# Optimization experiments

Measured on AMD Instinct MI355X. Metric: run time of the kernel, lower is better.

Reference implementation:

```python
"""Hybrid macaron decoder trunk with parallel head-group token mixing.

Each of DEPTH layers computes
  x = x + 1/2 * SwiGLU_1(RMSNorm(x))
  x = x + W_out . concat[ A(.), B(.), C(.) ]  applied to  RMSNorm(x) @ W_in
  x = x + 1/2 * SwiGLU_2(RMSNorm(x))
and the trunk ends with one RMSNorm.
  A: chunked causal spatial gating unit (gMLP): u * (tril(W_s) v + b), chunks of 128
  B: Conformer convolution module: GLU -> causal depthwise conv (31) -> LayerNorm -> swish
     (its closing pointwise projection is the B row-block of W_out)
  C: multi-scale causal mean pooling minus identity (PoolFormer), windows 2/4/8/16,
     per-group linear map and per-channel scale
Input  x: (BATCH, SEQ, D_MODEL) float32
Output y: (BATCH, SEQ, D_MODEL)
"""
import jax, jax.numpy as jnp
from jax import lax

D_MODEL = 1024
BATCH = 4
SEQ = 4096
DEPTH = 2

D_MIX = D_MODEL
HEAD_DIM = 64
SGU_DIM = 3 * D_MIX // 8
SGU_HEADS = SGU_DIM // HEAD_DIM
CONV_DIM = 3 * D_MIX // 8
POOL_DIM = D_MIX - SGU_DIM - CONV_DIM
POOL_WINDOWS = (2, 4, 8, 16)
POOL_GROUPS = len(POOL_WINDOWS)
POOL_GROUP_DIM = POOL_DIM // POOL_GROUPS
CHUNK = 128
CONV_WIDTH = 31
D_IN = 2 * SGU_DIM + 2 * CONV_DIM + POOL_DIM
D_FF = 2816
FFN_RESIDUAL_WEIGHT = 0.5
EPS = 1e-6


def rms_norm(x, g):
    xf = x.astype(jnp.float32)
    y = xf * lax.rsqrt(jnp.mean(xf * xf, axis=-1, keepdims=True) + EPS)
    return (y * g.astype(jnp.float32)).astype(x.dtype)


def layer_norm(x, g, b):
    xf = x.astype(jnp.float32)
    mu = jnp.mean(xf, axis=-1, keepdims=True)
    xc = xf - mu
    var = jnp.mean(xc * xc, axis=-1, keepdims=True)
    y = xc * lax.rsqrt(var + EPS) * g.astype(jnp.float32) + b.astype(jnp.float32)
    return y.astype(x.dtype)


def swiglu_ffn(h, w_gate, w_up, w_down):
    return (jax.nn.silu(h @ w_gate) * (h @ w_up)) @ w_down


def spatial_gating(u, v, ln_g, ln_b, w_s, b_s):
    bsz, t_len, _ = v.shape
    v = layer_norm(v, ln_g, ln_b)
    causal = jnp.tril(jnp.ones((CHUNK, CHUNK), dtype=bool))
    w = jnp.where(causal[None], w_s, jnp.zeros_like(w_s))
    vc = v.reshape(bsz, t_len // CHUNK, CHUNK, SGU_HEADS, HEAD_DIM)
    mixed = jnp.einsum('hpq,bnqhc->bnphc', w, vc) + b_s.T[None, None, :, :, None]
    return u * mixed.reshape(bsz, t_len, SGU_DIM)


def conformer_conv(val, gate, conv_w, conv_b, ln_g, ln_b):
    h = val * jax.nn.sigmoid(gate)
    h = lax.conv_general_dilated(
        h, conv_w[:, None, :].astype(h.dtype), window_strides=(1,),
        padding=((CONV_WIDTH - 1, 0),),
        dimension_numbers=('NWC', 'WIO', 'NWC'),
        feature_group_count=CONV_DIM) + conv_b
    h = layer_norm(h, ln_g, ln_b)
    return jax.nn.silu(h)


def multiscale_pool(p, pool_w, pool_scale):
    bsz, t_len, _ = p.shape
    pg = p.reshape(bsz, t_len, POOL_GROUPS, POOL_GROUP_DIM)
    csum = jnp.cumsum(pg.astype(jnp.float32), axis=1)
    pos = jnp.arange(1, t_len + 1, dtype=jnp.float32)
    means = []
    for g, w in enumerate(POOL_WINDOWS):
        cg = csum[:, :, g]
        lagged = jnp.pad(cg, ((0, 0), (w, 0), (0, 0)))[:, :t_len]
        count = jnp.minimum(pos, jnp.float32(w))[None, :, None]
        means.append((cg - lagged) / count)
    pooled = jnp.stack(means, axis=2).astype(p.dtype) - pg
    mixed = jnp.einsum('btgc,gcd->btgd', pooled, pool_w).reshape(bsz, t_len, POOL_DIM)
    return mixed * pool_scale


def hybrid_mixer(h, w_in, sgu_ln_g, sgu_ln_b, w_spatial, b_spatial,
                 conv_w, conv_b, conv_ln_g, conv_ln_b, pool_w, pool_scale, w_out):
    z = h @ w_in
    s1 = SGU_DIM
    s2 = 2 * SGU_DIM
    s3 = s2 + CONV_DIM
    s4 = s3 + CONV_DIM
    a_u, a_v, b_val, b_gate, c_in = z[..., :s1], z[..., s1:s2], z[..., s2:s3], z[..., s3:s4], z[..., s4:]
    a = spatial_gating(jax.nn.gelu(a_u, approximate=False), jax.nn.gelu(a_v, approximate=False),
                       sgu_ln_g, sgu_ln_b, w_spatial, b_spatial)
    b = conformer_conv(b_val, b_gate, conv_w, conv_b, conv_ln_g, conv_ln_b)
    c = multiscale_pool(c_in, pool_w, pool_scale)
    return jnp.concatenate([a, b, c], axis=-1) @ w_out


def setup_inputs(seed: int = 0) -> dict:
    key = jax.random.key(seed)
    ks = jax.random.split(key, 24)
    f32 = jnp.float32

    def nrm(k, shape, scale):
        return jax.random.normal(k, shape, f32) * scale

    L, D, F = DEPTH, D_MODEL, D_FF
    return {
        "x": jax.random.normal(ks[0], (BATCH, SEQ, D), f32),
        "ffn1_norm": 1.0 + nrm(ks[1], (L, D), 0.02),
        "ffn1_w_gate": nrm(ks[2], (L, D, F), D ** -0.5),
        "ffn1_w_up": nrm(ks[3], (L, D, F), D ** -0.5),
        "ffn1_w_down": nrm(ks[4], (L, F, D), F ** -0.5),
        "mix_norm": 1.0 + nrm(ks[5], (L, D), 0.02),
        "w_in": nrm(ks[6], (L, D, D_IN), D ** -0.5),
        "sgu_ln_g": 1.0 + nrm(ks[7], (L, SGU_DIM), 0.02),
        "sgu_ln_b": nrm(ks[8], (L, SGU_DIM), 0.02),
        "w_spatial": nrm(ks[9], (L, SGU_HEADS, CHUNK, CHUNK), CHUNK ** -0.5),
        "b_spatial": 1.0 + nrm(ks[10], (L, SGU_HEADS, CHUNK), 0.02),
        "conv_w": nrm(ks[11], (L, CONV_WIDTH, CONV_DIM), CONV_WIDTH ** -0.5),
        "conv_b": nrm(ks[12], (L, CONV_DIM), 0.02),
        "conv_ln_g": 1.0 + nrm(ks[13], (L, CONV_DIM), 0.02),
        "conv_ln_b": nrm(ks[14], (L, CONV_DIM), 0.02),
        "pool_w": nrm(ks[15], (L, POOL_GROUPS, POOL_GROUP_DIM, POOL_GROUP_DIM), POOL_GROUP_DIM ** -0.5),
        "pool_scale": 1.0 + nrm(ks[16], (L, POOL_DIM), 0.1),
        "w_out": nrm(ks[17], (L, D_MIX, D), D_MIX ** -0.5),
        "ffn2_norm": 1.0 + nrm(ks[18], (L, D), 0.02),
        "ffn2_w_gate": nrm(ks[19], (L, D, F), D ** -0.5),
        "ffn2_w_up": nrm(ks[20], (L, D, F), D ** -0.5),
        "ffn2_w_down": nrm(ks[21], (L, F, D), F ** -0.5),
        "final_norm": 1.0 + nrm(ks[22], (D,), 0.02),
    }


def reference(x, ffn1_norm, ffn1_w_gate, ffn1_w_up, ffn1_w_down, mix_norm, w_in,
              sgu_ln_g, sgu_ln_b, w_spatial, b_spatial, conv_w, conv_b, conv_ln_g, conv_ln_b,
              pool_w, pool_scale, w_out, ffn2_norm, ffn2_w_gate, ffn2_w_up, ffn2_w_down,
              final_norm):
    for l in range(DEPTH):
        x = x + FFN_RESIDUAL_WEIGHT * swiglu_ffn(rms_norm(x, ffn1_norm[l]),
                                                 ffn1_w_gate[l], ffn1_w_up[l], ffn1_w_down[l])
        x = x + hybrid_mixer(rms_norm(x, mix_norm[l]), w_in[l],
                             sgu_ln_g[l], sgu_ln_b[l], w_spatial[l], b_spatial[l],
                             conv_w[l], conv_b[l], conv_ln_g[l], conv_ln_b[l],
                             pool_w[l], pool_scale[l], w_out[l])
        x = x + FFN_RESIDUAL_WEIGHT * swiglu_ffn(rms_norm(x, ffn2_norm[l]),
                                                 ffn2_w_gate[l], ffn2_w_up[l], ffn2_w_down[l])
    return rms_norm(x, final_norm)
```

## Files before the change

kernel.hip:

```cpp
#include <hip/hip_runtime.h>
#include <hip/hip_cooperative_groups.h>
#include <cstdio>
#include <cstdint>
namespace cg = cooperative_groups;
namespace pg8 {
#define PG8_LAS __attribute__((address_space(3)))
typedef unsigned short bf16_t;
typedef short bf16x8 __attribute__((ext_vector_type(8)));
typedef float f32x4 __attribute__((ext_vector_type(4)));
typedef unsigned u32x4 __attribute__((ext_vector_type(4)));
constexpr int BM = 256, BK = 64, HALF = 128, HTB = HALF * BK * 2  , STAGE_BYTES = 8 * HTB, NXCD = 8, WGM = 8;

__host__ __device__ __forceinline__ int lds_byte(int r, int c) { const int st = (r >> 4) * 2 + (c >> 5), rr = r & 15, cc = c & 31, ob = rr * 64 + cc * 2; return st * 1024 + (ob ^ (((ob >> 9) & 1) << 5)); }
__host__ __device__ __forceinline__ void stage_rc(int b, int& R, int& C) { const int st = b / 1024, sb = b % 1024, swz = sb ^ (((sb >> 9) & 1) << 5); R = (st >> 1) * 16 + swz / 64; C = (st & 1) * 32 + (swz % 64) / 2; }
__host__ __device__ __forceinline__ int perm32(int rho) { const int n = rho >> 4, i = rho & 15; return 8 * (i >> 2) + 4 * n + (i & 3); }

struct Unit { int pm, pn; };
struct Gemm { const bf16_t* A; const bf16_t* Bt; int M, N, K; };

struct StaticOrder {
    int nM, nN, nwg, G, c;
    __host__ __device__ void init(int M, int N, int G_, int c_) { nM = M / BM; nN = N / BM; nwg = nM * nN; G = G_; c = c_; }
    __host__ __device__ bool next(int i, Unit& u) const {
        const long L = (long)i * G + c; if (L >= nwg) return false;
// ... 196 lines not shown
            PG8_WAIT_V(6); PG8_BAR; PG8_MMA(1, 1, At, B1); PG8_BAR;
            }
        }
        if constexpr (ALIGN_EPI) { if (wr == 0) PG8_BAR; }
        if constexpr (!Epi::AFTER_DRAIN) { E(acc, cur, wr, wc, fr, fq); S.done(cur); }
        if (!has_next) break;
#pragma unroll
        for (int a = 0; a < 2; ++a)
#pragma unroll
            for (int b = 0; b < 2; ++b)
#pragma unroll
                for (int m = 0; m < 4; ++m)
#pragma unroll
                    for (int n = 0; n < 2; ++n) acc[a][b][m][n] = (f32x4){0.f, 0.f, 0.f, 0.f};
        cur = nxt; cA = nA; cB = nB; ++ui;
        if constexpr (ALIGN_EPI) { if (wr == 1) PG8_BAR; }
    }
    PG8_WAIT_V(0);
    if constexpr (!ALIGN_EPI) { if (wr == 0) PG8_BAR; }
    PG8_BAR;
    if constexpr (Epi::AFTER_DRAIN) { E.fused(acc, cur, wr, wc, fr, fq, lds, wid, lane); S.done(cur); }
#undef PG8_SA
#undef PG8_SB
#undef PG8_STAGE
#undef PG8_LDA
#undef PG8_LDB
#undef PG8_MMA
#undef PG8_WAIT_V
#undef PG8_WAIT_L
#undef PG8_BAR
#undef PG8_SCHED
}
}

#ifndef MK_PER_PHASE
#define MK_PER_PHASE 0
#endif
#ifndef MK_PROBE
#define MK_PROBE 0
#endif
#define LAS __attribute__((address_space(3)))
using pg8::bf16_t; using pg8::f32x4; using pg8::u32x4; using pg8::bf16x8;
typedef unsigned u32x2 __attribute__((ext_vector_type(2)));

constexpr int M = 16384, SEQ = 4096, D = 1024, FF = 2816, DIN = 1792, NLAYER = 2;
constexpr int ZLD = 1408;
constexpr float EPS = 1e-6f;
constexpr int NPHASE = 16;
constexpr size_t MiB = 1u << 20;
constexpr size_t WS_SSQ = 1 * MiB, WS_W = 2 * MiB, WS_XB = 80 * MiB, WS_H = 112 * MiB, WS_Z = 112 * MiB, WS_Y = 156 * MiB;
constexpr size_t W_GU1 = 0, W_D1 = 11534336, W_IN = 17301504, W_OUT = 20971520, W_GU2 = 23068672, W_D2 = 34603008, W_LAYER = 40370176;
static_assert(WS_W + 2 * W_LAYER <= WS_XB && WS_Z + (size_t)M * ZLD * 2 <= WS_Y && WS_Y + (size_t)M * D * 2 <= WS_H + (size_t)M * FF * 2 && WS_H + (size_t)M * FF * 2 <= 256 * MiB, "ws map");
constexpr int LDS_BYTES = 147456;
constexpr int VT_LD = 136, PW_LD = 72;
constexpr int L_VT = 0, L_CW = 52224, L_PW = L_CW + 32 * 384 * 4;
static_assert(L_PW + 4 * 64 * PW_LD * 2 <= LDS_BYTES, "lds map");

__device__ __forceinline__ unsigned f2bf(float f) { unsigned u = __builtin_bit_cast(unsigned, f); return (u + 0x7fffu + ((u >> 16) & 1u)) >> 16; }
__device__ __forceinline__ unsigned pk2(float lo, float hi) { return f2bf(lo) | (f2bf(hi) << 16); }
__device__ __forceinline__ float bf_lo(unsigned w) { return __uint_as_float(w << 16); }
__device__ __forceinline__ float bf_hi(unsigned w) { return __uint_as_float(w & 0xffff0000u); }
__device__ __forceinline__ float wave_sum(float v) {
#pragma unroll
    for (int o = 1; o < 64; o <<= 1) v += __shfl_xor(v, o);
    return v;
}
__device__ __forceinline__ void ld6(const bf16_t* p, float (&v)[6]) {
    const unsigned* q = (const unsigned*)p; const unsigned a = q[0], b = q[1], c = q[2];
    v[0] = bf_lo(a); v[1] = bf_hi(a); v[2] = bf_lo(b); v[3] = bf_hi(b); v[4] = bf_lo(c); v[5] = bf_hi(c);
}

__device__ __forceinline__ int dst_row(int mode, int c) {
    if (mode == 0) return c;
    if (mode == 1) return 256 * (c >> 7) + (c & 127);
    if (mode == 2) return 256 * (c >> 7) + 128 + (c & 127);
    if (c < 768 || c >= 1536) return c;
    if (c < 1152) { const int j = c - 768; return 768 + 256 * (j >> 7) + (j & 127); }
    { const int j = c - 1152; return 768 + 256 * (j >> 7) + 128 + (j & 127); }
}
__device__ __forceinline__ void p0_transpose_item(const float* W, int K, int N, bf16_t* WT, int mode, const float* gk, LAS float* scr, int item, int lane) {
    const int nblk = N / 32, kb = item / nblk, nb = item % nblk, k0 = 64 * kb, n0 = 32 * nb;
#pragma unroll 8
    for (int i = 0; i < 32; ++i) { const int kk = 2 * i + (lane >> 5); float w = W[(size_t)(k0 + kk) * N + n0 + (lane & 31)]; if (gk) w *= gk[k0 + kk]; scr[kk * 33 + (lane & 31)] = w; }
    asm volatile("s_waitcnt lgkmcnt(0)" ::: "memory");
    const int c = lane & 7; const int dr0 = dst_row(mode, n0);
#pragma unroll
    for (int j = 0; j < 4; ++j) { const int n = (lane >> 3) + 8 * j; const LAS float* s = scr + (8 * c) * 33 + n;
        u32x4 o; o.x = pk2(s[0 * 33], s[1 * 33]); o.y = pk2(s[2 * 33], s[3 * 33]); o.z = pk2(s[4 * 33], s[5 * 33]); o.w = pk2(s[6 * 33], s[7 * 33]);
        *(u32x4*)(WT + (size_t)(dr0 + n) * K + k0 + 8 * c) = o; }
    asm volatile("s_waitcnt lgkmcnt(0)" ::: "memory");
}

#define XB_TMO      128
#define XB_XCNT(j)  (256  + 64 * (j))
#define XB_XSUB(j)  (1280 + 64 * (j))
#define XB_XGEN(j)  (2304 + 64 * (j))
#define XB_TOP      3328
#define XB_TOPGEN   3392
#define XCD_BAR_WORDS 3456
#define XB_SPIN_CAP (1u << 18)

__device__ __forceinline__ unsigned xb_ld(unsigned* p)              { return __hip_atomic_load(p, __ATOMIC_RELAXED, __HIP_MEMORY_SCOPE_AGENT); }
__device__ __forceinline__ unsigned xb_add(unsigned* p, unsigned v) { return __hip_atomic_fetch_add(p, v, __ATOMIC_RELAXED, __HIP_MEMORY_SCOPE_AGENT); }
__device__ __forceinline__ unsigned xb_xcc_id() { return (unsigned)__builtin_amdgcn_s_getreg((3 << 11) | 20) & 0xFu; }
#define XB_SPIN(cond, bar) do { unsigned _sp = 0; while (cond) { __builtin_amdgcn_s_sleep(1); \
    if ((++_sp & 255u) == 0u) { if (xb_ld(&(bar)[XB_TMO])) break; if (_sp > XB_SPIN_CAP) { atomicAdd(&(bar)[XB_TMO], 1u); break; } } } } while (0)

struct XcdBarrier {
    unsigned* bar; unsigned x;
    volatile LAS unsigned* st;
};

__device__ __forceinline__ XcdBarrier xcd_barrier_post(unsigned* bar, volatile LAS unsigned* st) {
    XcdBarrier b; b.bar = bar; b.x = xb_xcc_id(); b.st = st;
    if (threadIdx.x == 0) (void)xb_add(&bar[XB_XCNT(b.x)], 1u);
    return b;
}
__device__ __forceinline__ void xcd_barrier_complete(unsigned* bar, unsigned x, unsigned& nloc, unsigned& nx) {
    const unsigned G = gridDim.x * gridDim.y * gridDim.z;
    unsigned sum, cnt, mine, sp = 0u;
    for (;;) {
        sum = 0u; cnt = 0u; mine = 0u;
#pragma unroll
        for (unsigned j = 0; j < 16; ++j) { const unsigned c = xb_ld(&bar[XB_XCNT(j)]); sum += c; cnt += (c > 0u) ? 1u : 0u; mine = (j == x) ? c : mine; }
        if (sum == G) break;
        __builtin_amdgcn_s_sleep(1);
        if ((++sp & 255u) == 0u) { if (xb_ld(&bar[XB_TMO])) break; if (sp > XB_SPIN_CAP) { atomicAdd(&bar[XB_TMO], 1u); break; } }
    }
    nloc = mine > 0u ? mine : 1u; nx = cnt > 0u ? cnt : 1u;
}

__device__ __forceinline__ void xcd_barrier(const XcdBarrier& b) {
    asm volatile("s_waitcnt vmcnt(0)" ::: "memory");
    __syncthreads();
    if (threadIdx.x == 0) {
        unsigned* bar = b.bar;
        __builtin_amdgcn_s_waitcnt(0);
        unsigned nloc = b.st[0], nx = b.st[1];
        if (nloc == 0u) { xcd_barrier_complete(bar, b.x, nloc, nx); b.st[0] = nloc; b.st[1] = nx; }
        const unsigned old = xb_add(&bar[XB_XSUB(b.x)], 1u);
        const unsigned gen = old / nloc;
        if (old + 1u == (gen + 1u) * nloc) {
            __builtin_amdgcn_fence(__ATOMIC_RELEASE, "agent");
            asm volatile("s_waitcnt vmcnt(0)" ::: "memory");
            const unsigned og = xb_add(&bar[XB_TOP], 1u);
            const unsigned tg = og / nx;
            if (og + 1u == (tg + 1u) * nx) xb_add(&bar[XB_TOPGEN], 1u);
            else XB_SPIN(xb_ld(&bar[XB_TOPGEN]) == tg, bar);
            __builtin_amdgcn_fence(__ATOMIC_ACQUIRE, "agent");
            xb_add(&bar[XB_XGEN(b.x)], 1u);
            asm volatile("s_waitcnt vmcnt(0)" ::: "memory");
        } else {
            XB_SPIN(xb_ld(&bar[XB_XGEN(b.x)]) == gen, bar);
            __builtin_amdgcn_fence(__ATOMIC_ACQUIRE, "agent");
            asm volatile("s_waitcnt vmcnt(0)" ::: "memory");
        }
    }
    __syncthreads();
}

struct Args { const float* in[23]; float* out; unsigned char* ws; int ph_lo, ph_hi; };

__device__ __forceinline__ void prologue_phase(const Args& args, LAS unsigned char* lds, int lane, int wave, int G, int bx) {
    unsigned char* ws = args.ws;
    LAS float* scr = (LAS float*)(lds + wave * 16384);
    const int gw = bx * 8 + wave, NGW = G * 8;
    constexpr int I_G = (D / 64) * (FF / 32), I_D = (FF / 64) * (D / 32), I_IN = (D / 64) * (DIN / 32), I_OUT = (D / 64) * (D / 32);
    constexpr int I_LAYER = 4 * I_G + 2 * I_D + I_IN + I_OUT;
    for (int it = gw; it < NLAYER * I_LAYER; it += NGW) {
        const int l = it / I_LAYER; int r = it % I_LAYER;
        unsigned char* wl = ws + WS_W + (size_t)l * W_LAYER;
        const size_t oG = (size_t)l * D * FF, oD = (size_t)l * FF * D;
        if (r < I_G) { p0_transpose_item(args.in[2] + oG, D, FF, (bf16_t*)(wl + W_GU1), 1, args.in[1] + l * D, scr, r, lane); continue; } r -= I_G;
        if (r < I_G) { p0_transpose_item(args.in[3] + oG, D, FF, (bf16_t*)(wl + W_GU1), 2, args.in[1] + l * D, scr, r, lane); continue; } r -= I_G;
        if (r < I_D) { p0_transpose_item(args.in[4] + oD, FF, D, (bf16_t*)(wl + W_D1), 0, nullptr, scr, r, lane); continue; } r -= I_D;
        if (r < I_IN) { p0_transpose_item(args.in[6] + (size_t)l * D * DIN, D, DIN, (bf16_t*)(wl + W_IN), 3, args.in[5] + l * D, scr, r, lane); continue; } r -= I_IN;
        if (r < I_OUT) { p0_transpose_item(args.in[17] + (size_t)l * D * D, D, D, (bf16_t*)(wl + W_OUT), 0, nullptr, scr, r, lane); continue; } r -= I_OUT;
        if (r < I_G) { p0_transpose_item(args.in[19] + oG, D, FF, (bf16_t*)(wl + W_GU2), 1, args.in[18] + l * D, scr, r, lane); continue; } r -= I_G;
        if (r < I_G) { p0_transpose_item(args.in[20] + oG, D, FF, (bf16_t*)(wl + W_GU2), 2, args.in[18] + l * D, scr, r, lane); continue; } r -= I_G;
        p0_transpose_item(args.in[21] + oD, FF, D, (bf16_t*)(wl + W_D2), 0, nullptr, scr, r, lane);
    }
    const float* x = args.in[0]; bf16_t* xb = (bf16_t*)(ws + WS_XB); float* ssq = (float*)(ws + WS_SSQ);
    for (int m = gw; m < M; m += NGW) {
        const f32x4* xr = (const f32x4*)(x + (size_t)m * D) + lane;
        f32x4 v[4]; float s = 0.f;
#pragma unroll
        for (int j = 0; j < 4; ++j) { v[j] = xr[64 * j]; s += (v[j][0] * v[j][0] + v[j][1] * v[j][1]) + (v[j][2] * v[j][2] + v[j][3] * v[j][3]); }
        s = wave_sum(s);
        u32x2* o8 = (u32x2*)(xb + (size_t)m * D) + lane;
#pragma unroll
        for (int j = 0; j < 4; ++j) { u32x2 o; o.x = pk2(v[j][0], v[j][1]); o.y = pk2(v[j][2], v[j][3]); o8[64 * j] = o; }
        if (lane < 16) ssq[(size_t)m * 16 + lane] = (lane == 0) ? s : 0.f;
    }
}

__device__ __forceinline__ void final_phase(const Args& args, int lane, int wave, int G, int bx) {
    const float* ssq = (const float*)(args.ws + WS_SSQ); const float* g = args.in[22]; float* out = args.out;
    const int gw = bx * 8 + wave, NGW = G * 8;
    f32x4 gv[4];
#pragma unroll
    for (int j = 0; j < 4; ++j) gv[j] = ((const f32x4*)g)[lane + 64 * j];
    for (int m = gw; m < M; m += NGW) {
        float s = (lane < 16) ? ssq[(size_t)m * 16 + lane] : 0.f;
        s = wave_sum(s);
        const float rs = 1.0f / sqrtf(s * (1.0f / D) + EPS);
        f32x4* xr = (f32x4*)(out + (size_t)m * D) + lane;
#pragma unroll
        for (int j = 0; j < 4; ++j) { f32x4 v = xr[64 * j]; v = v * rs * gv[j]; xr[64 * j] = v; }
    }
}

__device__ __forceinline__ void mixer_phase(LAS unsigned char* lds, const bf16_t* Z, bf16_t* Y,
        const float* sgu_g, const float* sgu_b, const float* wsp, const float* bsp,
        const float* cw, const float* cbias, const float* cln_g, const float* cln_b,
        const float* pw, const float* ps, int tid, int lane, int wave, int G, int bx) {
    LAS bf16_t* VT = (LAS bf16_t*)(lds + L_VT);
    LAS float* CW = (LAS float*)(lds + L_CW);
    LAS bf16_t* PW = (LAS bf16_t*)(lds + L_PW);
    const int fr = lane & 15, kq = lane >> 4;
    for (int unit = bx; unit < 256; unit += G) {
        const int chunk = unit >> 1, half = unit & 1;
        const int cb0 = chunk * 128;
        __syncthreads();
        for (int i = tid; i < 32 * 384 / 4; i += 512) ((LAS f32x4*)CW)[i] = (i < 31 * 384 / 4) ? ((const f32x4*)cw)[i] : (f32x4){0.f, 0.f, 0.f, 0.f};
        for (int i = tid; i < 4 * 64 * 64; i += 512) { const int g = i >> 12, c = (i >> 6) & 63, d = i & 63; PW[(g * 64 + d) * PW_LD + c] = (bf16_t)f2bf(pw[i]); }
        {
            float gg[6], bb[6];
#pragma unroll
            for (int k = 0; k < 6; ++k) { gg[k] = sgu_g[6 * lane + k]; bb[k] = sgu_b[6 * lane + k]; }
#pragma unroll 4
            for (int qi = 0; qi < 16; ++qi) {
                const int q = 16 * wave + qi;
                float v[6]; ld6(Z + (size_t)(cb0 + q) * ZLD + 384 + 6 * lane, v);
                float s = ((v[0] + v[1]) + (v[2] + v[3])) + (v[4] + v[5]);
                const float mean = wave_sum(s) * (1.0f / 384.0f);
                float s2 = 0.f;
#pragma unroll
                for (int k = 0; k < 6; ++k) { v[k] -= mean; s2 += v[k] * v[k]; }
                const float rstd = 1.0f / sqrtf(wave_sum(s2) * (1.0f / 384.0f) + EPS);
                if ((lane >> 5) == half) {
#pragma unroll
                    for (int k = 0; k < 6; ++k) VT[(6 * (lane & 31) + k) * VT_LD + q] = (bf16_t)f2bf(v[k] * rstd * gg[k] + bb[k]);
                }
            }
        }
        __syncthreads();
        {
            const int p = 16 * wave + fr;
            const int nks = (wave >> 1) + 1;
#pragma unroll 1
            for (int hl = 0; hl < 3; ++hl) {
                const int h = 3 * half + hl;
                f32x4 accd[4];
#pragma unroll
                for (int ct = 0; ct < 4; ++ct) accd[ct] = (f32x4){0.f, 0.f, 0.f, 0.f};
                for (int ks = 0; ks < nks; ++ks) {
                    const int q0 = 32 * ks + 8 * kq;
                    const float* wp = wsp + ((size_t)h * 128 + p) * 128 + q0;
                    const f32x4 w0 = *(const f32x4*)wp, w1 = *(const f32x4*)(wp + 4);
                    u32x4 bw;
                    bw.x = pk2(q0 + 0 <= p ? w0[0] : 0.f, q0 + 1 <= p ? w0[1] : 0.f); bw.y = pk2(q0 + 2 <= p ? w0[2] : 0.f, q0 + 3 <= p ? w0[3] : 0.f);
                    bw.z = pk2(q0 + 4 <= p ? w1[0] : 0.f, q0 + 5 <= p ? w1[1] : 0.f); bw.w = pk2(q0 + 6 <= p ? w1[2] : 0.f, q0 + 7 <= p ? w1[3] : 0.f);
                    const bf16x8 bfrag = __builtin_bit_cast(bf16x8, bw);
#pragma unroll
                    for (int ct = 0; ct < 4; ++ct) {
                        const bf16x8 afrag = *(const LAS bf16x8*)(VT + (hl * 64 + 16 * ct + fr) * VT_LD + q0);
                        accd[ct] = __builtin_amdgcn_mfma_f32_16x16x32_bf16(afrag, bfrag, accd[ct], 0, 0, 0);
                    }
                }
                const float bs = bsp[h * 128 + p];
                const size_t trow = (size_t)(cb0 + p);
#pragma unroll
                for (int ct = 0; ct < 4; ++ct) {
                    const int c0 = h * 64 + 16 * ct + 4 * kq;
                    const u32x2 uu = *(const u32x2*)(Z + trow * ZLD + c0);
                    u32x2 o;
                    o.x = pk2(bf_lo(uu.x) * (accd[ct][0] + bs), bf_hi(uu.x) * (accd[ct][1] + bs));
                    o.y = pk2(bf_lo(uu.y) * (accd[ct][2] + bs), bf_hi(uu.y) * (accd[ct][3] + bs));
                    *(u32x2*)(Y + trow * D + c0) = o;
                }
            }
        }
        {
            float cbv[6], lg[6], lb[6];
#pragma unroll
            for (int k = 0; k < 6; ++k) { cbv[k] = cbias[6 * lane + k]; lg[k] = cln_g[6 * lane + k]; lb[k] = cln_b[6 * lane + k]; }
#pragma unroll 1
            for (int ti = 0; ti < 8; ++ti) {
                const int t = cb0 + 64 * half + 8 * wave + ti, tpos = t & (SEQ - 1);
                float a[6];
#pragma unroll
                for (int k = 0; k < 6; ++k) a[k] = cbv[k];
#pragma unroll 1
                for (int jb = 0; jb < 32; jb += 8) {
#pragma unroll
                    for (int jj = 0; jj < 8; ++jj) {
                        const int j = jb + jj; const int tt = tpos - 30 + j;
                        const bool valid = (tt >= 0) && (j < 31);
                        const int row = valid ? (t - 30 + j) : t;
                        float x[6]; ld6(Z + (size_t)row * ZLD + 768 + 6 * lane, x);
                        const LAS float* wr_ = CW + j * 384 + 6 * lane;
                        const float sc = valid ? 1.0f : 0.0f;
#pragma unroll
                        for (int k = 0; k < 6; ++k) a[k] += (wr_[k] * sc) * x[k];
                    }
                }
                float s = ((a[0] + a[1]) + (a[2] + a[3])) + (a[4] + a[5]);
                const float mean = wave_sum(s) * (1.0f / 384.0f);
                float s2 = 0.f;
#pragma unroll
                for (int k = 0; k < 6; ++k) { a[k] -= mean; s2 += a[k] * a[k]; }
                const float rstd = 1.0f / sqrtf(wave_sum(s2) * (1.0f / 384.0f) + EPS);
                float y[6];
#pragma unroll
                for (int k = 0; k < 6; ++k) { const float v = a[k] * rstd * lg[k] + lb[k]; y[k] = v / (1.0f + __expf(-v)); }
                unsigned* yo = (unsigned*)(Y + (size_t)t * D + 384 + 6 * lane);
                yo[0] = pk2(y[0], y[1]); yo[1] = pk2(y[2], y[3]); yo[2] = pk2(y[4], y[5]);
            }
        }
        {
            const int t = cb0 + 64 * half + 16 * (wave & 3) + fr, tpos = t & (SEQ - 1);
#pragma unroll 1
            for (int gi = 0; gi < 2; ++gi) {
                const int g = 2 * (wave >> 2) + gi, win = 2 << g;
                const float inv = 1.0f / (float)((tpos + 1 < win) ? (tpos + 1) : win);
                f32x4 accd[4];
#pragma unroll
                for (int dt = 0; dt < 4; ++dt) accd[dt] = (f32x4){0.f, 0.f, 0.f, 0.f};
#pragma unroll 1
                for (int ks = 0; ks < 2; ++ks) {
                    const int c0 = g * 64 + 32 * ks + 8 * kq;
                    const bf16_t* pp = Z + (size_t)t * ZLD + 1152 + c0;
                    const u32x4 cur = *(const u32x4*)pp;
                    float s[8] = {bf_lo(cur.x), bf_hi(cur.x), bf_lo(cur.y), bf_hi(cur.y), bf_lo(cur.z), bf_hi(cur.z), bf_lo(cur.w), bf_hi(cur.w)};
                    for (int i = 1; i < win; ++i) {
                        const bool valid = (i <= tpos);
                        const u32x4 r = *(const u32x4*)(pp - (valid ? (size_t)i * ZLD : 0));
                        const float sc = valid ? 1.0f : 0.0f;
                        s[0] += sc * bf_lo(r.x); s[1] += sc * bf_hi(r.x); s[2] += sc * bf_lo(r.y); s[3] += sc * bf_hi(r.y);
                        s[4] += sc * bf_lo(r.z); s[5] += sc * bf_hi(r.z); s[6] += sc * bf_lo(r.w); s[7] += sc * bf_hi(r.w);
                    }
                    u32x4 bw;
                    bw.x = pk2(s[0] * inv - bf_lo(cur.x), s[1] * inv - bf_hi(cur.x)); bw.y = pk2(s[2] * inv - bf_lo(cur.y), s[3] * inv - bf_hi(cur.y));
                    bw.z = pk2(s[4] * inv - bf_lo(cur.z), s[5] * inv - bf_hi(cur.z)); bw.w = pk2(s[6] * inv - bf_lo(cur.w), s[7] * inv - bf_hi(cur.w));
                    const bf16x8 bfrag = __builtin_bit_cast(bf16x8, bw);
#pragma unroll
                    for (int dt = 0; dt < 4; ++dt) {
                        const bf16x8 afrag = *(const LAS bf16x8*)(PW + (g * 64 + 16 * dt + fr) * PW_LD + 32 * ks + 8 * kq);
                        accd[dt] = __builtin_amdgcn_mfma_f32_16x16x32_bf16(afrag, bfrag, accd[dt], 0, 0, 0);
                    }
                }
#pragma unroll
                for (int dt = 0; dt < 4; ++dt) {
                    const int d0 = g * 64 + 16 * dt + 4 * kq;
                    const f32x4 sc = *(const f32x4*)(ps + d0);
                    u32x2 o; o.x = pk2(accd[dt][0] * sc[0], accd[dt][1] * sc[1]); o.y = pk2(accd[dt][2] * sc[2], accd[dt][3] * sc[3]);
                    *(u32x2*)(Y + (size_t)t * D + 768 + d0) = o;
                }
            }
        }
    }
}

__global__ void __launch_bounds__(512, 2) mk_fwd(Args args) {
    extern __shared__ __attribute__((aligned(16))) unsigned char lds_raw[];
    LAS unsigned char* lds = (LAS unsigned char*)lds_raw;
    const int tid = threadIdx.x, lane = tid & 63, wave = __builtin_amdgcn_readfirstlane(tid >> 6);
    const int G = gridDim.x, bx = blockIdx.x;
    unsigned* barw = (unsigned*)args.ws;
    volatile LAS unsigned* bst = (volatile LAS unsigned*)(lds + LDS_BYTES - 16);
    if (tid < 2) bst[tid] = 0u;
    if (bx == 0) for (int i = tid; i < XCD_BAR_WORDS; i += 512) __hip_atomic_store(barw + i, 0u, __ATOMIC_RELAXED, __HIP_MEMORY_SCOPE_AGENT);
    __syncthreads();
    if (args.ph_lo == 0) { prologue_phase(args, lds, lane, wave, G, bx);
#if MK_PROBE == 1
        __syncthreads(); prologue_phase(args, lds, lane, wave, G, bx);
#endif
        if (args.ph_hi > 1) cg::this_grid().sync(); }
    XcdBarrier xbar = xcd_barrier_post(barw, bst);
    const int plo = args.ph_lo < 1 ? 1 : args.ph_lo, phi = args.ph_hi > NPHASE - 1 ? NPHASE - 1 : args.ph_hi;
#pragma unroll 1
    for (int ph = plo; ph < phi; ++ph) {
        int tid_ = threadIdx.x; asm volatile("" : "+v"(tid_));
        const int lane_ = tid_ & 63, wave_ = __builtin_amdgcn_readfirstlane(tid_ >> 6);
        unsigned char* wsp_ = args.ws; asm volatile("" : "+s"(wsp_));
        bf16_t* XB = (bf16_t*)(wsp_ + WS_XB); bf16_t* HB = (bf16_t*)(wsp_ + WS_H); bf16_t* ZB = (bf16_t*)(wsp_ + WS_Z); bf16_t* YB = (bf16_t*)(wsp_ + WS_Y);
        float* SSQ = (float*)(wsp_ + WS_SSQ);
        const int l = (ph - 1) / 7, s = (ph - 1) % 7;
        unsigned char* wl = wsp_ + WS_W + (size_t)l * W_LAYER;
        if (s == 0 || s == 5) {
            pg8::Gemm g{XB, (const bf16_t*)(wl + (s == 0 ? W_GU1 : W_GU2)), M, 2 * FF, D};
            pg8::StaticOrder S; S.init(M, 2 * FF, G, bx);
            pg8::EpiSwiGLU E{HB, FF, SSQ};
            pg8::gemm_phase<pg8::EpiSwiGLU, pg8::StaticOrder, true, true>(lds, g, S, E);
#if MK_PROBE == 4
            __syncthreads(); pg8::gemm_phase<pg8::EpiSwiGLU, pg8::StaticOrder, true, true>(lds, g, S, E);
#endif
        } else if (s == 1 || s == 6 || s == 4) {
            pg8::Gemm g{s == 4 ? YB : HB, (const bf16_t*)(wl + (s == 1 ? W_D1 : (s == 6 ? W_D2 : W_OUT))), M, D, s == 4 ? D : FF};
            pg8::StaticOrder S; S.init(M, D, G, bx);
            pg8::EpiRes E{(l == 0 && s == 1) ? args.in[0] : args.out, args.out, XB, SSQ, s == 4 ? 1.0f : 0.5f};
            pg8::gemm_phase<pg8::EpiRes, pg8::StaticOrder, true, true>(lds, g, S, E);
        } else if (s == 2) {
            pg8::Gemm g{XB, (const bf16_t*)(wl + W_IN), M, DIN, D};
            pg8::StaticOrder S; S.init(M, DIN, G, bx);
            pg8::EpiWin E{ZB, ZLD, SSQ};
            pg8::gemm_phase<pg8::EpiWin, pg8::StaticOrder, true, true>(lds, g, S, E);
        } else {
            mixer_phase(lds, ZB, YB, args.in[7] + l * 384, args.in[8] + l * 384, args.in[9] + (size_t)l * 6 * 128 * 128, args.in[10] + l * 6 * 128,
                        args.in[11] + (size_t)l * 31 * 384, args.in[12] + l * 384, args.in[13] + l * 384, args.in[14] + l * 384,
                        args.in[15] + (size_t)l * 4 * 64 * 64, args.in[16] + l * 256, tid_, lane_, wave_, G, bx);
// ... 40 lines not shown
```

Before: 1.796 ms.

## Stage pool and conv inputs in LDS, register-tile conv, widen prologue transposes

The pooling branch now stages a 79-row halo tile of its Z slice in LDS, so the window sums read shared memory instead of re-reading global rows with masking. The depthwise conv stages a 94-row halo tile and computes 8 output rows per wave from a rotating register window, reusing each loaded row across 8 outputs. The weight-transpose prologue moves to 64x64 tiles with the gain applied once afterwards, and the x->bf16 pass handles two rows per wave. The SGU loads are hoisted and unrolled. LDS usage, register pressure and extra barriers all grow, which may reduce occupancy.

```diff
diff --git a/kernel.hip b/kernel.hip
--- a/kernel.hip
+++ b/kernel.hip
@@ -272,9 +272,6 @@
 constexpr size_t W_GU1 = 0, W_D1 = 11534336, W_IN = 17301504, W_OUT = 20971520, W_GU2 = 23068672, W_D2 = 34603008, W_LAYER = 40370176;
 static_assert(WS_W + 2 * W_LAYER <= WS_XB && WS_Z + (size_t)M * ZLD * 2 <= WS_Y && WS_Y + (size_t)M * D * 2 <= WS_H + (size_t)M * FF * 2 && WS_H + (size_t)M * FF * 2 <= 256 * MiB, "ws map");
 constexpr int LDS_BYTES = 147456;
-constexpr int VT_LD = 136, PW_LD = 72;
-constexpr int L_VT = 0, L_CW = 52224, L_PW = L_CW + 32 * 384 * 4;
-static_assert(L_PW + 4 * 64 * PW_LD * 2 <= LDS_BYTES, "lds map");
 
 __device__ __forceinline__ unsigned f2bf(float f) { unsigned u = __builtin_bit_cast(unsigned, f); return (u + 0x7fffu + ((u >> 16) & 1u)) >> 16; }
 __device__ __forceinline__ unsigned pk2(float lo, float hi) { return f2bf(lo) | (f2bf(hi) << 16); }
@@ -299,14 +296,20 @@
     { const int j = c - 1152; return 768 + 256 * (j >> 7) + 128 + (j & 127); }
 }
 __device__ __forceinline__ void p0_transpose_item(const float* W, int K, int N, bf16_t* WT, int mode, const float* gk, LAS float* scr, int item, int lane) {
-    const int nblk = N / 32, kb = item / nblk, nb = item % nblk, k0 = 64 * kb, n0 = 32 * nb;
-#pragma unroll 8
-    for (int i = 0; i < 32; ++i) { const int kk = 2 * i + (lane >> 5); float w = W[(size_t)(k0 + kk) * N + n0 + (lane & 31)]; if (gk) w *= gk[k0 + kk]; scr[kk * 33 + (lane & 31)] = w; }
+    const int nblk = N / 64, kb = item / nblk, nb = item % nblk, k0 = 64 * kb, n0 = 64 * nb;
+    const float* src = W + (size_t)k0 * N + n0;
+    float v[64];
+#pragma unroll
+    for (int i = 0; i < 64; ++i) v[i] = src[(size_t)i * N + lane];
+#pragma unroll
+    for (int i = 0; i < 64; ++i) scr[i * 65 + lane] = v[i];
     asm volatile("s_waitcnt lgkmcnt(0)" ::: "memory");
     const int c = lane & 7; const int dr0 = dst_row(mode, n0);
-#pragma unroll
-    for (int j = 0; j < 4; ++j) { const int n = (lane >> 3) + 8 * j; const LAS float* s = scr + (8 * c) * 33 + n;
-        u32x4 o; o.x = pk2(s[0 * 33], s[1 * 33]); o.y = pk2(s[2 * 33], s[3 * 33]); o.z = pk2(s[4 * 33], s[5 * 33]); o.w = pk2(s[6 * 33], s[7 * 33]);
+    f32x4 g0 = (f32x4){1.f, 1.f, 1.f, 1.f}, g1 = g0;
+    if (gk) { g0 = *(const f32x4*)(gk + k0 + 8 * c); g1 = *(const f32x4*)(gk + k0 + 8 * c + 4); }
+#pragma unroll
+    for (int j = 0; j < 8; ++j) { const int n = (lane >> 3) + 8 * j; const LAS float* s = scr + (8 * c) * 65 + n;
+        u32x4 o; o.x = pk2(s[0 * 65] * g0[0], s[1 * 65] * g0[1]); o.y = pk2(s[2 * 65] * g0[2], s[3 * 65] * g0[3]); o.z = pk2(s[4 * 65] * g1[0], s[5 * 65] * g1[1]); o.w = pk2(s[6 * 65] * g1[2], s[7 * 65] * g1[3]);
         *(u32x4*)(WT + (size_t)(dr0 + n) * K + k0 + 8 * c) = o; }
     asm volatile("s_waitcnt lgkmcnt(0)" ::: "memory");
 }
@@ -383,34 +386,41 @@
 
 __device__ __forceinline__ void prologue_phase(const Args& args, LAS unsigned char* lds, int lane, int wave, int G, int bx) {
     unsigned char* ws = args.ws;
-    LAS float* scr = (LAS float*)(lds + wave * 16384);
+    LAS float* scr = (LAS float*)(lds + wave * 16640);
     const int gw = bx * 8 + wave, NGW = G * 8;
-    constexpr int I_G = (D / 64) * (FF / 32), I_D = (FF / 64) * (D / 32), I_IN = (D / 64) * (DIN / 32), I_OUT = (D / 64) * (D / 32);
+    constexpr int I_G = (D / 64) * (FF / 64), I_D = (FF / 64) * (D / 64), I_IN = (D / 64) * (DIN / 64), I_OUT = (D / 64) * (D / 64);
     constexpr int I_LAYER = 4 * I_G + 2 * I_D + I_IN + I_OUT;
+#pragma unroll 1
     for (int it = gw; it < NLAYER * I_LAYER; it += NGW) {
         const int l = it / I_LAYER; int r = it % I_LAYER;
         unsigned char* wl = ws + WS_W + (size_t)l * W_LAYER;
         const size_t oG = (size_t)l * D * FF, oD = (size_t)l * FF * D;
-        if (r < I_G) { p0_transpose_item(args.in[2] + oG, D, FF, (bf16_t*)(wl + W_GU1), 1, args.in[1] + l * D, scr, r, lane); continue; } r -= I_G;
-        if (r < I_G) { p0_transpose_item(args.in[3] + oG, D, FF, (bf16_t*)(wl + W_GU1), 2, args.in[1] + l * D, scr, r, lane); continue; } r -= I_G;
-        if (r < I_D) { p0_transpose_item(args.in[4] + oD, FF, D, (bf16_t*)(wl + W_D1), 0, nullptr, scr, r, lane); continue; } r -= I_D;
-        if (r < I_IN) { p0_transpose_item(args.in[6] + (size_t)l * D * DIN, D, DIN, (bf16_t*)(wl + W_IN), 3, args.in[5] + l * D, scr, r, lane); continue; } r -= I_IN;
-        if (r < I_OUT) { p0_transpose_item(args.in[17] + (size_t)l * D * D, D, D, (bf16_t*)(wl + W_OUT), 0, nullptr, scr, r, lane); continue; } r -= I_OUT;
-        if (r < I_G) { p0_transpose_item(args.in[19] + oG, D, FF, (bf16_t*)(wl + W_GU2), 1, args.in[18] + l * D, scr, r, lane); continue; } r -= I_G;
-        if (r < I_G) { p0_transpose_item(args.in[20] + oG, D, FF, (bf16_t*)(wl + W_GU2), 2, args.in[18] + l * D, scr, r, lane); continue; } r -= I_G;
-        p0_transpose_item(args.in[21] + oD, FF, D, (bf16_t*)(wl + W_D2), 0, nullptr, scr, r, lane);
+        const float* W; const float* gk; bf16_t* WT; int K, N, mode;
+        if (r < I_G) { W = args.in[2] + oG; K = D; N = FF; WT = (bf16_t*)(wl + W_GU1); mode = 1; gk = args.in[1] + l * D; }
+        else if ((r -= I_G) < I_G) { W = args.in[3] + oG; K = D; N = FF; WT = (bf16_t*)(wl + W_GU1); mode = 2; gk = args.in[1] + l * D; }
+        else if ((r -= I_G) < I_D) { W = args.in[4] + oD; K = FF; N = D; WT = (bf16_t*)(wl + W_D1); mode = 0; gk = nullptr; }
+        else if ((r -= I_D) < I_IN) { W = args.in[6] + (size_t)l * D * DIN; K = D; N = DIN; WT = (bf16_t*)(wl + W_IN); mode = 3; gk = args.in[5] + l * D; }
+        else if ((r -= I_IN) < I_OUT) { W = args.in[17] + (size_t)l * D * D; K = D; N = D; WT = (bf16_t*)(wl + W_OUT); mode = 0; gk = nullptr; }
+        else if ((r -= I_OUT) < I_G) { W = args.in[19] + oG; K = D; N = FF; WT = (bf16_t*)(wl + W_GU2); mode = 1; gk = args.in[18] + l * D; }
+        else if ((r -= I_G) < I_G) { W = args.in[20] + oG; K = D; N = FF; WT = (bf16_t*)(wl + W_GU2); mode = 2; gk = args.in[18] + l * D; }
+        else { r -= I_G; W = args.in[21] + oD; K = FF; N = D; WT = (bf16_t*)(wl + W_D2); mode = 0; gk = nullptr; }
+        p0_transpose_item(W, K, N, WT, mode, gk, scr, r, lane);
     }
     const float* x = args.in[0]; bf16_t* xb = (bf16_t*)(ws + WS_XB); float* ssq = (float*)(ws + WS_SSQ);
-    for (int m = gw; m < M; m += NGW) {
+#pragma unroll 1
+    for (int m = 2 * gw; m < M; m += 2 * NGW) {
         const f32x4* xr = (const f32x4*)(x + (size_t)m * D) + lane;
-        f32x4 v[4]; float s = 0.f;
-#pragma unroll
-        for (int j = 0; j < 4; ++j) { v[j] = xr[64 * j]; s += (v[j][0] * v[j][0] + v[j][1] * v[j][1]) + (v[j][2] * v[j][2] + v[j][3] * v[j][3]); }
-        s = wave_sum(s);
+        f32x4 v[8]; float s0 = 0.f, s1 = 0.f;
+#pragma unroll
+        for (int j = 0; j < 8; ++j) v[j] = xr[64 * j];
+#pragma unroll
+        for (int j = 0; j < 4; ++j) { s0 += (v[j][0] * v[j][0] + v[j][1] * v[j][1]) + (v[j][2] * v[j][2] + v[j][3] * v[j][3]);
+                                      s1 += (v[j + 4][0] * v[j + 4][0] + v[j + 4][1] * v[j + 4][1]) + (v[j + 4][2] * v[j + 4][2] + v[j + 4][3] * v[j + 4][3]); }
+        s0 = wave_sum(s0); s1 = wave_sum(s1);
         u32x2* o8 = (u32x2*)(xb + (size_t)m * D) + lane;
 #pragma unroll
-        for (int j = 0; j < 4; ++j) { u32x2 o; o.x = pk2(v[j][0], v[j][1]); o.y = pk2(v[j][2], v[j][3]); o8[64 * j] = o; }
-        if (lane < 16) ssq[(size_t)m * 16 + lane] = (lane == 0) ? s : 0.f;
+        for (int j = 0; j < 8; ++j) { u32x2 o; o.x = pk2(v[j][0], v[j][1]); o.y = pk2(v[j][2], v[j][3]); o8[64 * j] = o; }
+        if (lane < 32) ssq[(size_t)m * 16 + lane] = (lane == 0) ? s0 : ((lane == 16) ? s1 : 0.f);
     }
 }
 
@@ -430,29 +440,44 @@
     }
 }
 
+constexpr int VT_LD = 136, PW_LD = 72, PS_LD = 264, GS_LD = 384;
+constexpr int L_VT = 0, L_PS = 52224, L_PW = L_PS + 79 * PS_LD * 2, L_END1 = L_PW + 4 * 64 * PW_LD * 2;
+constexpr int L_GS = 0, L_CW = 94 * GS_LD * 2, L_END2 = L_CW + 31 * 384 * 4;
+static_assert(L_END1 <= LDS_BYTES - 16 && L_END2 <= LDS_BYTES - 16, "lds map");
+typedef float f32x2_t __attribute__((ext_vector_type(2)));
+
 __device__ __forceinline__ void mixer_phase(LAS unsigned char* lds, const bf16_t* Z, bf16_t* Y,
         const float* sgu_g, const float* sgu_b, const float* wsp, const float* bsp,
         const float* cw, const float* cbias, const float* cln_g, const float* cln_b,
         const float* pw, const float* ps, int tid, int lane, int wave, int G, int bx) {
     LAS bf16_t* VT = (LAS bf16_t*)(lds + L_VT);
+    LAS bf16_t* PS = (LAS bf16_t*)(lds + L_PS);
+    LAS bf16_t* PW = (LAS bf16_t*)(lds + L_PW);
+    LAS bf16_t* GS = (LAS bf16_t*)(lds + L_GS);
     LAS float* CW = (LAS float*)(lds + L_CW);
-    LAS bf16_t* PW = (LAS bf16_t*)(lds + L_PW);
     const int fr = lane & 15, kq = lane >> 4;
+#pragma unroll 1
     for (int unit = bx; unit < 256; unit += G) {
         const int chunk = unit >> 1, half = unit & 1;
-        const int cb0 = chunk * 128;
+        const int cb0 = chunk * 128, t0 = cb0 + 64 * half, tpos0 = t0 & (SEQ - 1);
         __syncthreads();
-        for (int i = tid; i < 32 * 384 / 4; i += 512) ((LAS f32x4*)CW)[i] = (i < 31 * 384 / 4) ? ((const f32x4*)cw)[i] : (f32x4){0.f, 0.f, 0.f, 0.f};
         for (int i = tid; i < 4 * 64 * 64; i += 512) { const int g = i >> 12, c = (i >> 6) & 63, d = i & 63; PW[(g * 64 + d) * PW_LD + c] = (bf16_t)f2bf(pw[i]); }
+        for (int i = tid; i < 79 * 32; i += 512) { const int r = i >> 5, c16 = i & 31;
+            u32x4 v = (u32x4){0u, 0u, 0u, 0u};
+            if (tpos0 - 15 + r >= 0) v = *(const u32x4*)(Z + (size_t)(t0 - 15 + r) * ZLD + 1152 + 8 * c16);
+            *(LAS u32x4*)(PS + r * PS_LD + 8 * c16) = v; }
         {
             float gg[6], bb[6];
 #pragma unroll
             for (int k = 0; k < 6; ++k) { gg[k] = sgu_g[6 * lane + k]; bb[k] = sgu_b[6 * lane + k]; }
-#pragma unroll 4
+            unsigned raw[16][3];
+#pragma unroll
+            for (int qi = 0; qi < 16; ++qi) { const unsigned* q = (const unsigned*)(Z + (size_t)(cb0 + 16 * wave + qi) * ZLD + 384 + 6 * lane); raw[qi][0] = q[0]; raw[qi][1] = q[1]; raw[qi][2] = q[2]; }
+#pragma unroll
             for (int qi = 0; qi < 16; ++qi) {
                 const int q = 16 * wave + qi;
-                float v[6]; ld6(Z + (size_t)(cb0 + q) * ZLD + 384 + 6 * lane, v);
-                float s = ((v[0] + v[1]) + (v[2] + v[3])) + (v[4] + v[5]);
+                float v[6] = {bf_lo(raw[qi][0]), bf_hi(raw[qi][0]), bf_lo(raw[qi][1]), bf_hi(raw[qi][1]), bf_lo(raw[qi][2]), bf_hi(raw[qi][2])};
+                const float s = ((v[0] + v[1]) + (v[2] + v[3])) + (v[4] + v[5]);
                 const float mean = wave_sum(s) * (1.0f / 384.0f);
                 float s2 = 0.f;
 #pragma unroll
@@ -468,19 +493,26 @@
         {
             const int p = 16 * wave + fr;
             const int nks = (wave >> 1) + 1;
-#pragma unroll 1
+            const size_t trow = (size_t)(cb0 + p);
+#pragma unroll
             for (int hl = 0; hl < 3; ++hl) {
                 const int h = 3 * half + hl;
+                f32x4 w0[4], w1[4];
+#pragma unroll
+                for (int ks = 0; ks < 4; ++ks) if (ks < nks) { const float* wp = wsp + ((size_t)h * 128 + p) * 128 + 32 * ks + 8 * kq; w0[ks] = *(const f32x4*)wp; w1[ks] = *(const f32x4*)(wp + 4); }
+                u32x2 uu[4];
+#pragma unroll
+                for (int ct = 0; ct < 4; ++ct) uu[ct] = *(const u32x2*)(Z + trow * ZLD + h * 64 + 16 * ct + 4 * kq);
+                const float bs = bsp[h * 128 + p];
                 f32x4 accd[4];
 #pragma unroll
                 for (int ct = 0; ct < 4; ++ct) accd[ct] = (f32x4){0.f, 0.f, 0.f, 0.f};
-                for (int ks = 0; ks < nks; ++ks) {
+#pragma unroll
+                for (int ks = 0; ks < 4; ++ks) if (ks < nks) {
                     const int q0 = 32 * ks + 8 * kq;
-                    const float* wp = wsp + ((size_t)h * 128 + p) * 128 + q0;
-                    const f32x4 w0 = *(const f32x4*)wp, w1 = *(const f32x4*)(wp + 4);
                     u32x4 bw;
-                    bw.x = pk2(q0 + 0 <= p ? w0[0] : 0.f, q0 + 1 <= p ? w0[1] : 0.f); bw.y = pk2(q0 + 2 <= p ? w0[2] : 0.f, q0 + 3 <= p ? w0[3] : 0.f);
-                    bw.z = pk2(q0 + 4 <= p ? w1[0] : 0.f, q0 + 5 <= p ? w1[1] : 0.f); bw.w = pk2(q0 + 6 <= p ? w1[2] : 0.f, q0 + 7 <= p ? w1[3] : 0.f);
+                    bw.x = pk2(q0 + 0 <= p ? w0[ks][0] : 0.f, q0 + 1 <= p ? w0[ks][1] : 0.f); bw.y = pk2(q0 + 2 <= p ? w0[ks][2] : 0.f, q0 + 3 <= p ? w0[ks][3] : 0.f);
+                    bw.z = pk2(q0 + 4 <= p ? w1[ks][0] : 0.f, q0 + 5 <= p ? w1[ks][1] : 0.f); bw.w = pk2(q0 + 6 <= p ? w1[ks][2] : 0.f, q0 + 7 <= p ? w1[ks][3] : 0.f);
                     const bf16x8 bfrag = __builtin_bit_cast(bf16x8, bw);
 #pragma unroll
                     for (int ct = 0; ct < 4; ++ct) {
@@ -488,58 +520,18 @@
                         accd[ct] = __builtin_amdgcn_mfma_f32_16x16x32_bf16(afrag, bfrag, accd[ct], 0, 0, 0);
                     }
                 }
-                const float bs = bsp[h * 128 + p];
-                const size_t trow = (size_t)(cb0 + p);
 #pragma unroll
                 for (int ct = 0; ct < 4; ++ct) {
                     const int c0 = h * 64 + 16 * ct + 4 * kq;
-                    const u32x2 uu = *(const u32x2*)(Z + trow * ZLD + c0);
                     u32x2 o;
-                    o.x = pk2(bf_lo(uu.x) * (accd[ct][0] + bs), bf_hi(uu.x) * (accd[ct][1] + bs));
-                    o.y = pk2(bf_lo(uu.y) * (accd[ct][2] + bs), bf_hi(uu.y) * (accd[ct][3] + bs));
+                    o.x = pk2(bf_lo(uu[ct].x) * (accd[ct][0] + bs), bf_hi(uu[ct].x) * (accd[ct][1] + bs));
+                    o.y = pk2(bf_lo(uu[ct].y) * (accd[ct][2] + bs), bf_hi(uu[ct].y) * (accd[ct][3] + bs));
                     *(u32x2*)(Y + trow * D + c0) = o;
                 }
             }
         }
         {
-            float cbv[6], lg[6], lb[6];
-#pragma unroll
-            for (int k = 0; k < 6; ++k) { cbv[k] = cbias[6 * lane + k]; lg[k] = cln_g[6 * lane + k]; lb[k] = cln_b[6 * lane + k]; }
-#pragma unroll 1
-            for (int ti = 0; ti < 8; ++ti) {
-                const int t = cb0 + 64 * half + 8 * wave + ti, tpos = t & (SEQ - 1);
-                float a[6];
-#pragma unroll
-                for (int k = 0; k < 6; ++k) a[k] = cbv[k];
-#pragma unroll 1
-                for (int jb = 0; jb < 32; jb += 8) {
-#pragma unroll
-                    for (int jj = 0; jj < 8; ++jj) {
-                        const int j = jb + jj; const int tt = tpos - 30 + j;
-                        const bool valid = (tt >= 0) && (j < 31);
-                        const int row = valid ? (t - 30 + j) : t;
-                        float x[6]; ld6(Z + (size_t)row * ZLD + 768 + 6 * lane, x);
-                        const LAS float* wr_ = CW + j * 384 + 6 * lane;
-                        const float sc = valid ? 1.0f : 0.0f;
-#pragma unroll
-                        for (int k = 0; k < 6; ++k) a[k] += (wr_[k] * sc) * x[k];
-                    }
-                }
-                float s = ((a[0] + a[1]) + (a[2] + a[3])) + (a[4] + a[5]);
-                const float mean = wave_sum(s) * (1.0f / 384.0f);
-                float s2 = 0.f;
-#pragma unroll
-                for (int k = 0; k < 6; ++k) { a[k] -= mean; s2 += a[k] * a[k]; }
-                const float rstd = 1.0f / sqrtf(wave_sum(s2) * (1.0f / 384.0f) + EPS);
-                float y[6];
-#pragma unroll
-                for (int k = 0; k < 6; ++k) { const float v = a[k] * rstd * lg[k] + lb[k]; y[k] = v / (1.0f + __expf(-v)); }
-                unsigned* yo = (unsigned*)(Y + (size_t)t * D + 384 + 6 * lane);
-                yo[0] = pk2(y[0], y[1]); yo[1] = pk2(y[2], y[3]); yo[2] = pk2(y[4], y[5]);
-            }
-        }
-        {
-            const int t = cb0 + 64 * half + 16 * (wave & 3) + fr, tpos = t & (SEQ - 1);
+            const int tl = 16 * (wave & 3) + fr, t = t0 + tl, tpos = tpos0 + tl;
 #pragma unroll 1
             for (int gi = 0; gi < 2; ++gi) {
                 const int g = 2 * (wave >> 2) + gi, win = 2 << g;
@@ -547,18 +539,17 @@
                 f32x4 accd[4];
 #pragma unroll
                 for (int dt = 0; dt < 4; ++dt) accd[dt] = (f32x4){0.f, 0.f, 0.f, 0.f};
-#pragma unroll 1
+#pragma unroll
                 for (int ks = 0; ks < 2; ++ks) {
                     const int c0 = g * 64 + 32 * ks + 8 * kq;
-                    const bf16_t* pp = Z + (size_t)t * ZLD + 1152 + c0;
-                    const u32x4 cur = *(const u32x4*)pp;
+                    const LAS bf16_t* pp = PS + (15 + tl) * PS_LD + c0;
+                    const u32x4 cur = *(const LAS u32x4*)pp;
                     float s[8] = {bf_lo(cur.x), bf_hi(cur.x), bf_lo(cur.y), bf_hi(cur.y), bf_lo(cur.z), bf_hi(cur.z), bf_lo(cur.w), bf_hi(cur.w)};
+#pragma unroll 4
                     for (int i = 1; i < win; ++i) {
-                        const bool valid = (i <= tpos);
-                        const u32x4 r = *(const u32x4*)(pp - (valid ? (size_t)i * ZLD : 0));
-                        const float sc = valid ? 1.0f : 0.0f;
-                        s[0] += sc * bf_lo(r.x); s[1] += sc * bf_hi(r.x); s[2] += sc * bf_lo(r.y); s[3] += sc * bf_hi(r.y);
-                        s[4] += sc * bf_lo(r.z); s[5] += sc * bf_hi(r.z); s[6] += sc * bf_lo(r.w); s[7] += sc * bf_hi(r.w);
+                        const u32x4 r = *(const LAS u32x4*)(pp - i * PS_LD);
+                        s[0] += bf_lo(r.x); s[1] += bf_hi(r.x); s[2] += bf_lo(r.y); s[3] += bf_hi(r.y);
+                        s[4] += bf_lo(r.z); s[5] += bf_hi(r.z); s[6] += bf_lo(r.w); s[7] += bf_hi(r.w);
                     }
                     u32x4 bw;
                     bw.x = pk2(s[0] * inv - bf_lo(cur.x), s[1] * inv - bf_hi(cur.x)); bw.y = pk2(s[2] * inv - bf_lo(cur.y), s[3] * inv - bf_hi(cur.y));
@@ -577,6 +568,52 @@
                     u32x2 o; o.x = pk2(accd[dt][0] * sc[0], accd[dt][1] * sc[1]); o.y = pk2(accd[dt][2] * sc[2], accd[dt][3] * sc[3]);
                     *(u32x2*)(Y + (size_t)t * D + 768 + d0) = o;
                 }
+            }
+        }
+        __syncthreads();
+        for (int i = tid; i < 31 * 384 / 4; i += 512) ((LAS f32x4*)CW)[i] = ((const f32x4*)cw)[i];
+        for (int i = tid; i < 94 * 48; i += 512) { const int r = i / 48, c16 = i % 48;
+            u32x4 v = (u32x4){0u, 0u, 0u, 0u};
+            if (tpos0 - 30 + r >= 0) v = *(const u32x4*)(Z + (size_t)(t0 - 30 + r) * ZLD + 768 + 8 * c16);
+            *(LAS u32x4*)(GS + r * GS_LD + 8 * c16) = v; }
+        __syncthreads();
+        {
+            f32x2_t acc[8][3], wn[8][3];
+            {
+                const f32x2_t b0 = *(const f32x2_t*)(cbias + 6 * lane), b1 = *(const f32x2_t*)(cbias + 6 * lane + 2), b2 = *(const f32x2_t*)(cbias + 6 * lane + 4);
+#pragma unroll
+                for (int i = 0; i < 8; ++i) { acc[i][0] = b0; acc[i][1] = b1; acc[i][2] = b2; }
+            }
+            const LAS unsigned* gbase = (const LAS unsigned*)(GS + (8 * wave) * GS_LD + 6 * lane);
+#pragma unroll
+            for (int r = 0; r < 7; ++r) { const LAS unsigned* gp = gbase + r * (GS_LD / 2); const unsigned a = gp[0], b = gp[1], c = gp[2];
+                wn[r][0] = (f32x2_t){bf_lo(a), bf_hi(a)}; wn[r][1] = (f32x2_t){bf_lo(b), bf_hi(b)}; wn[r][2] = (f32x2_t){bf_lo(c), bf_hi(c)}; }
+#pragma unroll
+            for (int j = 0; j < 31; ++j) {
+                { const LAS unsigned* gp = gbase + (j + 7) * (GS_LD / 2); const unsigned a = gp[0], b = gp[1], c = gp[2]; const int sl = (j + 7) & 7;
+                  wn[sl][0] = (f32x2_t){bf_lo(a), bf_hi(a)}; wn[sl][1] = (f32x2_t){bf_lo(b), bf_hi(b)}; wn[sl][2] = (f32x2_t){bf_lo(c), bf_hi(c)}; }
+                const LAS f32x2_t* wp = (const LAS f32x2_t*)(CW + j * 384 + 6 * lane);
+                const f32x2_t w0 = wp[0], w1 = wp[1], w2 = wp[2];
+#pragma unroll
+                for (int i = 0; i < 8; ++i) { const int sl = (j + i) & 7; acc[i][0] += w0 * wn[sl][0]; acc[i][1] += w1 * wn[sl][1]; acc[i][2] += w2 * wn[sl][2]; }
+            }
+            float lg[6], lb[6];
+#pragma unroll
+            for (int k = 0; k < 6; ++k) { lg[k] = cln_g[6 * lane + k]; lb[k] = cln_b[6 * lane + k]; }
+#pragma unroll
+            for (int i = 0; i < 8; ++i) {
+                float a[6] = {acc[i][0].x, acc[i][0].y, acc[i][1].x, acc[i][1].y, acc[i][2].x, acc[i][2].y};
+                const float s = ((a[0] + a[1]) + (a[2] + a[3])) + (a[4] + a[5]);
+                const float mean = wave_sum(s) * (1.0f / 384.0f);
+                float s2 = 0.f;
+#pragma unroll
+                for (int k = 0; k < 6; ++k) { a[k] -= mean; s2 += a[k] * a[k]; }
+                const float rstd = 1.0f / sqrtf(wave_sum(s2) * (1.0f / 384.0f) + EPS);
+                float y[6];
+#pragma unroll
+                for (int k = 0; k < 6; ++k) { const float v = a[k] * rstd * lg[k] + lb[k]; y[k] = v / (1.0f + __expf(-v)); }
+                unsigned* yo = (unsigned*)(Y + (size_t)(t0 + 8 * wave + i) * D + 384 + 6 * lane);
+                yo[0] = pk2(y[0], y[1]); yo[1] = pk2(y[2], y[3]); yo[2] = pk2(y[4], y[5]);
             }
         }
     }
```

After: 1.597 ms. -11.1%, faster.
